# Kernel optimization log

Measured on AMD Instinct MI355X. Metric: run time of the kernel, lower is better.

The kernel has to match this reference:

```python
"""Hybrid decoder layer: parallel head groups (Hymba style) of differential attention with ALiBi
and a short gated depthwise convolution mixer, sharing one pre-RMSNorm, one combined input
projection and one output projection, followed by a pre-RMSNorm SwiGLU FFN; 16 learned meta
tokens are prepended before the first layer and dropped after the final RMSNorm.

Inputs:  x (BATCH, SEQ, D_MODEL) float32, plus per-layer parameters stacked over DEPTH.
Output:  (BATCH, SEQ, D_MODEL).
"""
import math
import jax, jax.numpy as jnp
from jax import lax
import numpy as np

D_MODEL = 2048
BATCH = 8
SEQ = 2048
DEPTH = 1

N_META = 16
ATTN_WIDTH = D_MODEL // 2
CONV_WIDTH = D_MODEL - ATTN_WIDTH
N_ATTN_HEADS = 8
V_HEAD_DIM = ATTN_WIDTH // N_ATTN_HEADS
QK_HEAD_DIM = V_HEAD_DIM // 2
CONV_K = 3
QK_WIDTH = N_ATTN_HEADS * 2 * QK_HEAD_DIM
IN_WIDTH = 2 * QK_WIDTH + ATTN_WIDTH + 3 * CONV_WIDTH
D_FF = int(math.ceil(8 * D_MODEL / 3 / 256) * 256)
Q_BLOCK = 128
NORM_EPS = 1e-6
HEAD_NORM_EPS = 1e-5


def rmsnorm(x, g, eps=NORM_EPS):
    xf = x.astype(jnp.float32)
    y = xf * lax.rsqrt(jnp.mean(xf * xf, axis=-1, keepdims=True) + eps)
    return (y * g.astype(jnp.float32)).astype(x.dtype)


def alibi_slopes(n_heads):
    return jnp.asarray(2.0 ** (-8.0 * (np.arange(n_heads) + 1) / n_heads), dtype=jnp.float32)


def diff_attention(q, k, v, lam, head_g, lambda_init):
    """q,k: (B,T,H,2,dk); v: (B,T,H,dv); lam scalar. Causal, ALiBi on both maps.
    Sweeps 128-query blocks over all keys. Returns (B,T,H*dv)."""
    b, t, h, _, dk = q.shape
    dv = v.shape[-1]
    n_blk = t // Q_BLOCK
    scale = 1.0 / math.sqrt(dk)
    slopes = alibi_slopes(h)
    kf = k.astype(jnp.float32)
    vf = v.astype(jnp.float32)
    kpos = jnp.arange(t)
    lam = lam.astype(jnp.float32)

    def block(i):
        start = i * Q_BLOCK
        qb = lax.dynamic_slice_in_dim(q, start, Q_BLOCK, axis=1).astype(jnp.float32)
        s = jnp.einsum('bqhmd,bkhmd->bhmqk', qb, kf) * scale
        qpos = start + jnp.arange(Q_BLOCK)
        dist = (qpos[:, None] - kpos[None, :]).astype(jnp.float32)
        bias = jnp.where(dist >= 0, -slopes[:, None, None] * dist, -jnp.inf)
        p = jax.nn.softmax(s + bias[None, :, None], axis=-1)
        w = p[:, :, 0] - lam * p[:, :, 1]
        return jnp.einsum('bhqk,bkhd->bqhd', w, vf)

    o = lax.map(block, jnp.arange(n_blk))
    o = jnp.transpose(o, (1, 0, 2, 3, 4)).reshape(b, t, h, dv)
    o = o * lax.rsqrt(jnp.mean(o * o, axis=-1, keepdims=True) + HEAD_NORM_EPS)
    o = o * head_g.astype(jnp.float32) * (1.0 - lambda_init)
    return o.reshape(b, t, h * dv).astype(v.dtype)


def short_gated_conv(bg, cg, hin, conv_w):
    """y = B * causal_depthwise_conv3(C * h). Inputs (B,T,W); conv_w (K,W)."""
    u = cg * hin
    t = u.shape[1]
    up = jnp.pad(u, ((0, 0), (CONV_K - 1, 0), (0, 0)))
    y = sum(up[:, j:j + t, :] * conv_w[j] for j in range(CONV_K))
    return bg * y


def setup_inputs(seed: int = 0) -> dict:
    key = jax.random.key(seed)
    ks = jax.random.split(key, 16)
    f32 = jnp.float32
    L, D = DEPTH, D_MODEL
    x = jax.random.normal(ks[0], (BATCH, SEQ, D), f32)
    meta = jax.random.normal(ks[1], (N_META, D), f32)
    norm1_g = 1.0 + 0.02 * jax.random.normal(ks[2], (L, D), f32)
    w_in = jax.random.normal(ks[3], (L, D, IN_WIDTH), f32) * D ** -0.5
    lambda_q1 = 0.1 * jax.random.normal(ks[4], (L, QK_HEAD_DIM), f32)
    lambda_k1 = 0.1 * jax.random.normal(ks[5], (L, QK_HEAD_DIM), f32)
    lambda_q2 = 0.1 * jax.random.normal(ks[6], (L, QK_HEAD_DIM), f32)
    lambda_k2 = 0.1 * jax.random.normal(ks[7], (L, QK_HEAD_DIM), f32)
    head_g = 1.0 + 0.02 * jax.random.normal(ks[8], (L, V_HEAD_DIM), f32)
    conv_w = jax.random.normal(ks[9], (L, CONV_K, CONV_WIDTH), f32) * CONV_K ** -0.5
    w_out = jax.random.normal(ks[10], (L, D, D), f32) * D ** -0.5
    norm2_g = 1.0 + 0.02 * jax.random.normal(ks[11], (L, D), f32)
    w_gate = jax.random.normal(ks[12], (L, D, D_FF), f32) * D ** -0.5
    w_up = jax.random.normal(ks[13], (L, D, D_FF), f32) * D ** -0.5
    w_down = jax.random.normal(ks[14], (L, D_FF, D), f32) * D_FF ** -0.5
    norm_f_g = 1.0 + 0.02 * jax.random.normal(ks[15], (D,), f32)
    return {"x": x, "meta": meta, "norm1_g": norm1_g, "w_in": w_in,
            "lambda_q1": lambda_q1, "lambda_k1": lambda_k1,
            "lambda_q2": lambda_q2, "lambda_k2": lambda_k2,
            "head_g": head_g, "conv_w": conv_w, "w_out": w_out,
            "norm2_g": norm2_g, "w_gate": w_gate, "w_up": w_up,
            "w_down": w_down, "norm_f_g": norm_f_g}


def reference(x, meta, norm1_g, w_in, lambda_q1, lambda_k1, lambda_q2, lambda_k2,
              head_g, conv_w, w_out, norm2_g, w_gate, w_up, w_down, norm_f_g):
    b, s, d = x.shape
    t = s + N_META
    t_pad = ((t + Q_BLOCK - 1) // Q_BLOCK) * Q_BLOCK
    h = jnp.concatenate([jnp.broadcast_to(meta[None].astype(x.dtype), (b, N_META, d)), x], axis=1)
    h = jnp.pad(h, ((0, 0), (0, t_pad - t), (0, 0)))
    splits = np.cumsum([QK_WIDTH, QK_WIDTH, ATTN_WIDTH, CONV_WIDTH, CONV_WIDTH]).tolist()

    for l in range(DEPTH):
        lambda_init = 0.8 - 0.6 * math.exp(-0.3 * l)
        a = rmsnorm(h, norm1_g[l])
        proj = a @ w_in[l]
        q, k, v, bg, cg, hin = jnp.split(proj, splits, axis=-1)
        q = q.reshape(b, t_pad, N_ATTN_HEADS, 2, QK_HEAD_DIM)
        k = k.reshape(b, t_pad, N_ATTN_HEADS, 2, QK_HEAD_DIM)
        v = v.reshape(b, t_pad, N_ATTN_HEADS, V_HEAD_DIM)
        lam = (jnp.exp(jnp.sum(lambda_q1[l].astype(jnp.float32) * lambda_k1[l].astype(jnp.float32)))
               - jnp.exp(jnp.sum(lambda_q2[l].astype(jnp.float32) * lambda_k2[l].astype(jnp.float32)))
               + lambda_init)
        attn_out = diff_attention(q, k, v, lam, head_g[l], lambda_init)
        conv_out = short_gated_conv(bg, cg, hin, conv_w[l])
        h = h + jnp.concatenate([attn_out, conv_out], axis=-1) @ w_out[l]
        f = rmsnorm(h, norm2_g[l])
        h = h + (jax.nn.silu(f @ w_gate[l]) * (f @ w_up[l])) @ w_down[l]

    out = rmsnorm(h, norm_f_g)
    return out[:, N_META:N_META + s, :]
```

## Files before the change

kernel.hip:

```cpp
#include <hip/hip_runtime.h>
#include <hip/hip_cooperative_groups.h>
#include <cstdio>
#include <cstdint>
#include <cmath>
namespace pg8 {
#define PG8_LAS __attribute__((address_space(3)))
typedef unsigned short bf16_t;
typedef short bf16x8 __attribute__((ext_vector_type(8)));
typedef float f32x4 __attribute__((ext_vector_type(4)));
typedef unsigned u32x4 __attribute__((ext_vector_type(4)));
constexpr int BM = 256, BK = 64, HALF = 128, HTB = HALF * BK * 2  , STAGE_BYTES = 8 * HTB, NXCD = 8, WGM = 8;

__host__ __device__ __forceinline__ int lds_byte(int r, int c) { const int st = (r >> 4) * 2 + (c >> 5), rr = r & 15, cc = c & 31, ob = rr * 64 + cc * 2; return st * 1024 + (ob ^ (((ob >> 9) & 1) << 5)); }
__host__ __device__ __forceinline__ void stage_rc(int b, int& R, int& C) { const int st = b / 1024, sb = b % 1024, swz = sb ^ (((sb >> 9) & 1) << 5); R = (st >> 1) * 16 + swz / 64; C = (st & 1) * 32 + (swz % 64) / 2; }
__host__ __device__ __forceinline__ int perm32(int rho) { const int n = rho >> 4, i = rho & 15; return 8 * (i >> 2) + 4 * n + (i & 3); }

struct Unit { int pm, pn; };
struct Gemm { const bf16_t* A; const bf16_t* Bt; int M, N, K; };

struct StaticOrder {
    int nM, nN, nwg, G, c;
    __host__ __device__ void init(int M, int N, int G_, int c_) { nM = M / BM; nN = N / BM; nwg = nM * nN; G = G_; c = c_; }
    __host__ __device__ bool next(int i, Unit& u) const {
        const long L = (long)i * G + c; if (L >= nwg) return false;
        int wgid = (int)L; { const int q = nwg / NXCD, r = nwg % NXCD, xcd = wgid % NXCD, off = wgid / NXCD; wgid = (xcd < r ? xcd * (q + 1) : r * (q + 1) + (xcd - r) * q) + off; }
        const int nig = WGM * nN, gid = wgid / nig, fm = gid * WGM, gsz = (nM - fm) < WGM ? (nM - fm) : WGM;
        u.pm = fm + ((wgid % nig) % gsz); u.pn = (wgid % nig) / gsz; return true;
    }
    __device__ __forceinline__ void a_ready(const Unit&) const {}
    __device__ __forceinline__ void done(const Unit&) const {}
};

__device__ __forceinline__ unsigned cvt_pk_bf16(float lo, float hi) { unsigned r; asm volatile("v_cvt_pk_bf16_f32 %0, %1, %2" : "=v"(r) : "v"(lo), "v"(hi)); return r; }
typedef float f32x2 __attribute__((ext_vector_type(2)));
struct EpiProj {
    static constexpr bool PERM = true, AFTER_DRAIN = false;
    bf16_t* O; float qscale;
    __device__ __forceinline__ void operator()(const f32x4 (&acc)[2][2][4][2], const Unit& u, int wr, int wc, int fr, int fq) const {
        const int row0 = u.pm * BM + wr * 64 + fr; const int colt = u.pn * BM;
        const float sc = (colt < 1024) ? qscale : 1.f;
        const int col0 = colt + wc * 32 + 8 * fq;
#pragma unroll
        for (int ai = 0; ai < 2; ++ai)
#pragma unroll
            for (int m = 0; m < 4; ++m) { bf16_t* rowp = O + (size_t)(row0 + ai * HALF + m * 16) * 6144 + col0;
#pragma unroll
                for (int bj = 0; bj < 2; ++bj) { const f32x4 v0 = acc[ai][bj][m][0] * sc, v1 = acc[ai][bj][m][1] * sc;
                    u32x4 w; w.x = cvt_pk_bf16(v0[0], v0[1]); w.y = cvt_pk_bf16(v0[2], v0[3]); w.z = cvt_pk_bf16(v1[0], v1[1]); w.w = cvt_pk_bf16(v1[2], v1[3]);
                    *(u32x4*)(rowp + bj * HALF) = w; } }
    }
};
template <bool WB> struct EpiRes {
    static constexpr bool PERM = true, AFTER_DRAIN = false;
    const float* X; float* H; bf16_t* Hb; float* ssq;
    __device__ __forceinline__ void operator()(const f32x4 (&acc)[2][2][4][2], const Unit& u, int wr, int wc, int fr, int fq) const {
        const int row0 = u.pm * BM + wr * 64 + fr; const int col0 = u.pn * BM + wc * 32 + 8 * fq;
#pragma unroll
        for (int ai = 0; ai < 2; ++ai)
#pragma unroll
            for (int m = 0; m < 4; ++m) { const int row = row0 + ai * HALF + m * 16; float ss = 0.f;
#pragma unroll
                for (int bj = 0; bj < 2; ++bj) { const size_t off = (size_t)row * 2048 + col0 + bj * HALF;
                    const f32x4 x0 = *(const f32x4*)(X + off), x1 = *(const f32x4*)(X + off + 4);
                    const f32x4 v0 = acc[ai][bj][m][0] + x0, v1 = acc[ai][bj][m][1] + x1;
                    *(f32x4*)(H + off) = v0; *(f32x4*)(H + off + 4) = v1;
                    if (WB) { u32x4 w; w.x = cvt_pk_bf16(v0[0], v0[1]); w.y = cvt_pk_bf16(v0[2], v0[3]); w.z = cvt_pk_bf16(v1[0], v1[1]); w.w = cvt_pk_bf16(v1[2], v1[3]); *(u32x4*)(Hb + off) = w; }
                    ss += (v0[0] * v0[0] + v0[1] * v0[1]) + (v0[2] * v0[2] + v0[3] * v0[3]) + (v1[0] * v1[0] + v1[1] * v1[1]) + (v1[2] * v1[2] + v1[3] * v1[3]); }
                ss += __shfl_xor(ss, 16); ss += __shfl_xor(ss, 32);
                if (fq == 0) atomicAdd(ssq + row, ss); }
    }
};
struct EpiGU {
    static constexpr bool PERM = true, AFTER_DRAIN = false;
    bf16_t* O; const float* ssq;
    __device__ __forceinline__ void operator()(const f32x4 (&acc)[2][2][4][2], const Unit& u, int wr, int wc, int fr, int fq) const {
        const int row0 = u.pm * BM + wr * 64 + fr; const int col0 = u.pn * HALF + wc * 32 + 8 * fq;
#pragma unroll
        for (int ai = 0; ai < 2; ++ai)
#pragma unroll
            for (int m = 0; m < 4; ++m) { const int row = row0 + ai * HALF + m * 16;
                const float rs = __builtin_amdgcn_rsqf(ssq[row] * (1.0f / 2048.0f) + 1e-6f);
                float a[8];
#pragma unroll
                for (int n = 0; n < 2; ++n)
#pragma unroll
                    for (int e = 0; e < 4; ++e) { const float g = acc[ai][0][m][n][e] * rs, up = acc[ai][1][m][n][e] * rs;
                        a[n * 4 + e] = g * __builtin_amdgcn_rcpf(1.0f + __builtin_amdgcn_exp2f(-1.4426950408889634f * g)) * up; }
                u32x4 w; w.x = cvt_pk_bf16(a[0], a[1]); w.y = cvt_pk_bf16(a[2], a[3]); w.z = cvt_pk_bf16(a[4], a[5]); w.w = cvt_pk_bf16(a[6], a[7]);
                *(u32x4*)(O + (size_t)row * 5632 + col0) = w; }
    }
};
template <class Epi, class Sched, bool ALIGN_EPI = false, bool SP2 = false>
__device__ __forceinline__ void gemm_phase(PG8_LAS unsigned char* lds, const Gemm g, const Sched& S, const Epi& E) {
    const int tid = threadIdx.x, wid = __builtin_amdgcn_readfirstlane(tid >> 6), lane = tid & 63, wr = wid >> 2, wc = wid & 3, fr = lane & 15, fq = lane >> 4;
    const int K = g.K, nt = K / BK;
    unsigned voffA[2], voffB[2];
#pragma unroll
    for (int i = 0; i < 2; ++i) { int R, C; stage_rc(tid * 16 + i * 8192, R, C); const int Rb = Epi::PERM ? ((R & ~31) + perm32(R & 31)) : R;
        voffA[i] = (unsigned)(R * K + C) * 2u; voffB[i] = (unsigned)(Rb * K + C) * 2u; }
    const size_t kstep = (size_t)(BK * 2);
    const size_t hstep = (size_t)HALF * K * 2;
    const size_t tstep = 2 * hstep;
    const unsigned ldsw = (unsigned)wid * 1024u;
    const int aoff = lds_byte(wr * 64 + fr, fq * 8), boff = lds_byte(wc * 32 + fr, fq * 8);
#define PG8_SA(b, h) (((b) * 2 + (h)) * HTB)
#define PG8_SB(b, h) ((4 + (b) * 2 + (h)) * HTB)
#define PG8_STAGE(bufoff, gbase, voff) do { _Pragma("unroll") for (int _i = 0; _i < 2; ++_i) \
        __builtin_amdgcn_global_load_lds((const unsigned*)((const char*)(gbase) + (voff)[_i]), (PG8_LAS unsigned*)(lds + (bufoff) + ldsw + _i * 8192), 16, 0, 0); } while (0)
#define PG8_LDA(dst, b, h) do { _Pragma("unroll") for (int m = 0; m < 4; ++m) _Pragma("unroll") for (int k = 0; k < 2; ++k) dst[m][k] = *(const PG8_LAS bf16x8*)(lds + PG8_SA(b, h) + aoff + m * 2048 + k * 1024); } while (0)
#define PG8_LDB(dst, b, h) do { _Pragma("unroll") for (int n = 0; n < 2; ++n) _Pragma("unroll") for (int k = 0; k < 2; ++k) dst[n][k] = *(const PG8_LAS bf16x8*)(lds + PG8_SB(b, h) + boff + n * 2048 + k * 1024); } while (0)
#define PG8_MMA(ai, bj, At, Bt) do { __builtin_amdgcn_s_setprio(1); _Pragma("unroll") for (int m = 0; m < 4; ++m) _Pragma("unroll") for (int n = 0; n < 2; ++n) _Pragma("unroll") for (int k = 0; k < 2; ++k) \
        acc[ai][bj][m][n] = __builtin_amdgcn_mfma_f32_16x16x32_bf16(Bt[n][k], At[m][k], acc[ai][bj][m][n], 0, 0, 0); __builtin_amdgcn_s_setprio(0); } while (0)
#define PG8_WAIT_V(n) asm volatile("s_waitcnt vmcnt(" #n ")" ::: "memory")
#define PG8_WAIT_L(n) asm volatile("s_waitcnt lgkmcnt(" #n ")" ::: "memory")
#define PG8_BAR __builtin_amdgcn_s_barrier()
#define PG8_SCHED __builtin_amdgcn_sched_barrier(0)
    Unit cur, nxt; int ui = 0;
    if (!S.next(0, cur)) return;
    f32x4 acc[2][2][4][2];
#pragma unroll
    for (int a = 0; a < 2; ++a)
#pragma unroll
        for (int b = 0; b < 2; ++b)
#pragma unroll
            for (int m = 0; m < 4; ++m)
#pragma unroll
                for (int n = 0; n < 2; ++n) acc[a][b][m][n] = (f32x4){0.f, 0.f, 0.f, 0.f};
    bf16x8 At[4][2], B0[2][2], B1[2][2];
    const char* cA = (const char*)g.A + (size_t)cur.pm * tstep; const char* cB = (const char*)g.Bt + (size_t)cur.pn * tstep;
    S.a_ready(cur);
    if constexpr (SP2) {
        PG8_STAGE(PG8_SB(0, 0), cB, voffB); PG8_STAGE(PG8_SB(0, 1), cB + hstep, voffB); PG8_STAGE(PG8_SA(0, 0), cA, voffA); PG8_STAGE(PG8_SA(0, 1), cA + hstep, voffA);
        if (wr == 1) PG8_BAR;
        PG8_WAIT_V(2); PG8_BAR;
        PG8_STAGE(PG8_SB(1, 0), cB + kstep, voffB); PG8_STAGE(PG8_SA(1, 0), cA + kstep, voffA); PG8_STAGE(PG8_SB(1, 1), cB + hstep + kstep, voffB);
        PG8_WAIT_V(6); PG8_BAR;
    } else {
        PG8_STAGE(PG8_SB(0, 0), cB, voffB); PG8_STAGE(PG8_SA(0, 0), cA, voffA); PG8_STAGE(PG8_SB(0, 1), cB + hstep, voffB); PG8_STAGE(PG8_SA(0, 1), cA + hstep, voffA);
        if (wr == 1) PG8_BAR;
        PG8_WAIT_V(4); PG8_BAR;
        PG8_STAGE(PG8_SB(1, 0), cB + kstep, voffB); PG8_STAGE(PG8_SA(1, 0), cA + kstep, voffA); PG8_STAGE(PG8_SB(1, 1), cB + hstep + kstep, voffB);
        PG8_WAIT_V(6); PG8_BAR;
    }
    for (;;) {
        const bool has_next = S.next(ui + 1, nxt);
        const char* nA = has_next ? (const char*)g.A + (size_t)nxt.pm * tstep : cA; const char* nB = has_next ? (const char*)g.Bt + (size_t)nxt.pn * tstep : cB;
        for (int t = 0; t < nt; t += 2) {
            const bool last = (t == nt - 2);
            const char* a1 = cA + (size_t)(t + 1) * kstep;
// ... 140 lines not shown
#pragma unroll
                for (int r = 0; r < 16; ++r) { const int kp = 64 * j + crow(r, hi); if (kp > qp) s0[r] = -INFINITY; if (kp + 32 > qp) s1[r] = -INFINITY; }
            }
            float mt = fmaxf(s0[0], s1[0]);
#pragma unroll
            for (int r = 1; r < 16; ++r) mt = fmaxf(mt, fmaxf(s0[r], s1[r]));
            mt = swap_max(mt);
            if (__any(mt > mref + THR)) {
                const float mnew = fmaxf(mref, mt);
                const float alpha = __builtin_amdgcn_exp2f(mref - mnew);
                lsum *= alpha;
#pragma unroll
                for (int c = 0; c < 4; ++c)
#pragma unroll
                    for (int r = 0; r < 16; ++r) O[c][r] *= alpha;
                mref = mnew;
            }
            float ps = 0.f;
#pragma unroll
            for (int r = 0; r < 16; ++r) { s0[r] = __builtin_amdgcn_exp2f(s0[r] - mref); s1[r] = __builtin_amdgcn_exp2f(s1[r] - mref); ps += s0[r] + s1[r]; }
            lsum += ps;
            bf16x8 pf[4];
#pragma unroll
            for (int s = 0; s < 4; ++s) { u32x4 w;
                if (s < 2) { w.x = cvtpk(s0[8 * s + 0], s0[8 * s + 1]); w.y = cvtpk(s0[8 * s + 2], s0[8 * s + 3]); w.z = cvtpk(s0[8 * s + 4], s0[8 * s + 5]); w.w = cvtpk(s0[8 * s + 6], s0[8 * s + 7]); }
                else { w.x = cvtpk(s1[8 * s - 16], s1[8 * s - 15]); w.y = cvtpk(s1[8 * s - 14], s1[8 * s - 13]); w.z = cvtpk(s1[8 * s - 12], s1[8 * s - 11]); w.w = cvtpk(s1[8 * s - 10], s1[8 * s - 9]); }
                pf[s] = __builtin_bit_cast(bf16x8, w); }
            AT_LAS const unsigned char* vb = lds + 32768 + buf * 16384;
#pragma unroll
            for (int s = 0; s < 4; ++s)
#pragma unroll
                for (int c = 0; c < 4; ++c) {
                    const s16x4 lo = vtr(vb + (s >> 1) * 8192 + (s & 1) * 4096 + voff[0][c]);
                    const s16x4 hh = vtr(vb + (s >> 1) * 8192 + (s & 1) * 4096 + 2048 + voff[1][c]);
                    const bf16x8 vf = __builtin_shufflevector(lo, hh, 0, 1, 2, 3, 4, 5, 6, 7);
                    O[c] = AT_MFMA(vf, pf[s], O[c]);
                }
        }
        if (j + 1 < NT) AT_STORET(buf ^ 1);
        __syncthreads();
    }
    lsum = swap_add(lsum);
    const float inv = 1.0f / lsum;
    AT_LAS f32x4* xch = (AT_LAS f32x4*)(lds + qblk * 16384) + lane;
    if (map == 1) {
#pragma unroll
        for (int c = 0; c < 4; ++c)
#pragma unroll
            for (int g = 0; g < 4; ++g) xch[(c * 4 + g) * 64] = (f32x4){O[c][4 * g] * inv, O[c][4 * g + 1] * inv, O[c][4 * g + 2] * inv, O[c][4 * g + 3] * inv};
    }
    __syncthreads();
    if (map == 0) {
        float ms = 0.f;
#pragma unroll
        for (int c = 0; c < 4; ++c)
#pragma unroll
            for (int g = 0; g < 4; ++g) { const f32x4 o2 = xch[(c * 4 + g) * 64];
#pragma unroll
                for (int e = 0; e < 4; ++e) { const float o = O[c][4 * g + e] * inv - lam * o2[e]; O[c][4 * g + e] = o; ms += o * o; } }
        ms = swap_add(ms);
        const float rn = __builtin_amdgcn_rsqf(ms * (1.0f / 128.0f) + 1e-5f) * 0.8f;
        bf16_t* orow = cat + (size_t)qrow_g * 2048 + h * 128 + 4 * hi;
#pragma unroll
        for (int c = 0; c < 4; ++c)
#pragma unroll
            for (int g = 0; g < 4; ++g) { const f32x4 hg = *(const f32x4*)(head_g + 32 * c + 8 * g + 4 * hi);
                u32x2 w; w.x = cvtpk(O[c][4 * g] * rn * hg[0], O[c][4 * g + 1] * rn * hg[1]); w.y = cvtpk(O[c][4 * g + 2] * rn * hg[2], O[c][4 * g + 3] * rn * hg[3]);
                *(u32x2*)(orow + 32 * c + 8 * g) = w; }
    }
    __syncthreads();
#undef AT_LOADT
#undef AT_STORET
}
}

namespace cg = cooperative_groups;
#define GAS __attribute__((address_space(1)))
#define LAS __attribute__((address_space(3)))
typedef unsigned short bf16;
typedef unsigned v4u __attribute__((ext_vector_type(4)));
typedef unsigned v2u __attribute__((ext_vector_type(2)));
typedef float f32x4 __attribute__((ext_vector_type(4)));
constexpr int NWAVES = 8;
constexpr int BATCH = 8, SEQ = 2048, DM = 2048, M = BATCH * SEQ, NMETA = 16, INW = 6144, DFF = 5632, NGU = 2 * DFF;
constexpr float NORM_EPS = 1e-6f;
constexpr float C2 = 0.125f * 1.4426950408889634f;
constexpr size_t MiB = 1u << 20;
constexpr size_t WS_CTL = 0, CTL_ZERO_BYTES = 1 * MiB;
constexpr size_t WS_METAP = 1 * MiB;
constexpr size_t WS_MPART = 2 * MiB;
constexpr size_t WS_WIN = 6 * MiB, WS_WOUT = 30 * MiB, WS_WGU = 38 * MiB, WS_WDN = 82 * MiB;
constexpr size_t WS_A = 104 * MiB;
constexpr size_t WS_PROJ = 168 * MiB;
constexpr size_t WS_CAT = 360 * MiB, WS_END = 424 * MiB;
constexpr int LDS_BYTES = 147456;
constexpr int MP_KC = 8, MP_COLS = 5120;

__device__ __forceinline__ float wave_sum(float v) {
#pragma unroll
    for (int o = 1; o < 64; o <<= 1) v += __shfl_xor(v, o);
    return v;
}
__device__ __forceinline__ float bf2f(unsigned short h) { return __uint_as_float(((unsigned)h) << 16); }
#define LDS_WAIT() asm volatile("s_waitcnt lgkmcnt(0)" ::: "memory")

__device__ __forceinline__ void tr_item(const float* __restrict__ W, int N, int k0, int n0, const float* __restrict__ kscale, bf16* __restrict__ out, int out_ld, int out_row0, LAS float* scr, int lane) {
#pragma unroll 16
    for (int i = 0; i < 64; ++i) { float v = W[(size_t)(k0 + i) * N + n0 + lane]; if (kscale) v *= kscale[k0 + i]; scr[i * 65 + lane] = v; }
    LDS_WAIT(); asm volatile("" ::: "memory");
    const int c = lane & 7;
#pragma unroll
    for (int j = 0; j < 8; ++j) { const int n = (lane >> 3) + 8 * j; const LAS float* s = scr + (8 * c) * 65 + n;
        v4u o; o.x = pg8::cvt_pk_bf16(s[0 * 65], s[1 * 65]); o.y = pg8::cvt_pk_bf16(s[2 * 65], s[3 * 65]); o.z = pg8::cvt_pk_bf16(s[4 * 65], s[5 * 65]); o.w = pg8::cvt_pk_bf16(s[6 * 65], s[7 * 65]);
        *(v4u*)(out + (size_t)(out_row0 + n) * out_ld + k0 + 8 * c) = o; }
    LDS_WAIT(); asm volatile("" ::: "memory");
}

struct Args { const float* in[16]; float* out; unsigned char* ws; };

__global__ void __launch_bounds__(NWAVES * 64, 2) hymba_fwd(Args args) {
    extern __shared__ __attribute__((aligned(16))) unsigned char lds_raw[];
    cg::grid_group grid = cg::this_grid();
    LAS unsigned char* lds = (LAS unsigned char*)lds_raw;
    const int tid = threadIdx.x, lane = tid & 63, wave = __builtin_amdgcn_readfirstlane(tid >> 6);
    const int G = gridDim.x, bx = blockIdx.x;
    const int vcu = (G % 8 == 0) ? (bx % 8) * (G / 8) + bx / 8 : bx;
    const int gw = __builtin_amdgcn_readfirstlane(vcu * NWAVES + wave), NGW = G * NWAVES;
    unsigned char* ws = args.ws;
    const float* x = args.in[0]; const float* meta = args.in[1]; const float* g1 = args.in[2]; const float* w_in = args.in[3];
    const float* head_g = args.in[8]; const float* conv_w = args.in[9]; const float* w_out = args.in[10]; const float* g2 = args.in[11];
    const float* w_gate = args.in[12]; const float* w_up = args.in[13]; const float* w_down = args.in[14]; const float* gf = args.in[15];
    float* out = args.out;
    float* ssq1 = (float*)(ws + WS_CTL); float* ssq2 = ssq1 + M;
    bf16* metap = (bf16*)(ws + WS_METAP); float* mpart = (float*)(ws + WS_MPART);
    bf16* Win_t = (bf16*)(ws + WS_WIN); bf16* Wout_t = (bf16*)(ws + WS_WOUT); bf16* Wgu_t = (bf16*)(ws + WS_WGU); bf16* Wdn_t = (bf16*)(ws + WS_WDN);
    bf16* Abuf = (bf16*)(ws + WS_A); bf16* proj = (bf16*)(ws + WS_PROJ); bf16* act = (bf16*)(ws + WS_PROJ); bf16* cat = (bf16*)(ws + WS_CAT);

    {
        for (int task = gw; task < 80 * MP_KC; task += NGW) {
            const int cc = task % 80, kc = task / 80; const int col = 1024 + cc * 64 + lane;
            float acc[16];
#pragma unroll
            for (int r = 0; r < 16; ++r) acc[r] = 0.f;
#pragma unroll 4
            for (int k = kc * 256; k < kc * 256 + 256; ++k) { const float w = w_in[(size_t)k * INW + col] * g1[k];
#pragma unroll
                for (int r = 0; r < 16; ++r) acc[r] = fmaf(meta[r * DM + k], w, acc[r]); }
#pragma unroll
            for (int r = 0; r < 16; ++r) mpart[(size_t)(kc * 16 + r) * MP_COLS + cc * 64 + lane] = acc[r];
        }
        LAS float* scr = (LAS float*)(lds + wave * 16640);
        constexpr int I_IN = 32 * 96, I_OUT = 32 * 32, I_G = 32 * 88, I_D = 88 * 32, NITEMS = I_IN + I_OUT + 2 * I_G + I_D;
        for (int it = gw; it < NITEMS; it += NGW) {
            int r = it;
            if (r < I_IN) { tr_item(w_in, INW, 64 * (r / 96), 64 * (r % 96), nullptr, Win_t, DM, 64 * (r % 96), scr, lane); continue; } r -= I_IN;
            if (r < I_OUT) { tr_item(w_out, DM, 64 * (r / 32), 64 * (r % 32), nullptr, Wout_t, DM, 64 * (r % 32), scr, lane); continue; } r -= I_OUT;
            if (r < I_G) { const int n0 = 64 * (r % 88); tr_item(w_gate, DFF, 64 * (r / 88), n0, g2, Wgu_t, DM, 256 * (n0 / 128) + (n0 % 128), scr, lane); continue; } r -= I_G;
            if (r < I_G) { const int n0 = 64 * (r % 88); tr_item(w_up, DFF, 64 * (r / 88), n0, g2, Wgu_t, DM, 256 * (n0 / 128) + 128 + (n0 % 128), scr, lane); continue; } r -= I_G;
            tr_item(w_down, DM, 64 * (r / 32), 64 * (r % 32), nullptr, Wdn_t, DFF, 64 * (r % 32), scr, lane);
        }
        for (int m = gw; m < M; m += NGW) {
            const f32x4* xr = (const f32x4*)(x + (size_t)m * DM) + lane; f32x4 v[8]; float s = 0.f;
#pragma unroll
            for (int j = 0; j < 8; ++j) { v[j] = xr[64 * j]; s += (v[j].x * v[j].x + v[j].y * v[j].y) + (v[j].z * v[j].z + v[j].w * v[j].w); }
            const float rs = __builtin_amdgcn_rsqf(wave_sum(s) * (1.0f / DM) + NORM_EPS);
            v2u* o8 = (v2u*)(Abuf + (size_t)m * DM) + lane;
#pragma unroll
            for (int j = 0; j < 8; ++j) { const f32x4 g = ((const f32x4*)g1)[64 * j + lane]; v2u w; w.x = pg8::cvt_pk_bf16(v[j].x * rs * g.x, v[j].y * rs * g.y); w.y = pg8::cvt_pk_bf16(v[j].z * rs * g.z, v[j].w * rs * g.w); o8[64 * j] = w; }
        }
    }
    grid.sync();

    if (bx < 16) {
        const int r = bx; float s = 0.f;
        for (int k = lane; k < DM; k += 64) { const float v = meta[r * DM + k]; s += v * v; }
        const float rs = __builtin_amdgcn_rsqf(wave_sum(s) * (1.0f / DM) + NORM_EPS);
        for (int c = tid; c < MP_COLS; c += NWAVES * 64) { float a = 0.f;
#pragma unroll
            for (int kc = 0; kc < MP_KC; ++kc) a += mpart[(size_t)(kc * 16 + r) * MP_COLS + c];
            metap[(size_t)r * INW + 1024 + c] = (bf16)(pg8::cvt_pk_bf16(a * rs, 0.f) & 0xffffu); }
    }
    {
        pg8::Gemm g{Abuf, Win_t, M, INW, DM}; pg8::StaticOrder S; S.init(M, INW, G, bx);
        pg8::EpiProj E{proj, C2};
        pg8::gemm_phase<pg8::EpiProj, pg8::StaticOrder, true, true>(lds, g, S, E);
    }
    grid.sync();

    {
        float lam;
        { const float a = args.in[4][lane] * args.in[5][lane], c = args.in[6][lane] * args.in[7][lane];
          lam = __expf(wave_sum(a)) - __expf(wave_sum(c)) + 0.2f; }
        for (int pi = vcu; pi < 512; pi += G) {
            const int bh = pi >> 3, s = pi & 7;
            at::attn_unit(lds, proj, metap, cat, head_g, bh >> 3, bh & 7, 15 - s, lam);
            at::attn_unit(lds, proj, metap, cat, head_g, bh >> 3, bh & 7, s, lam);
        }
        for (int idx = vcu * (NWAVES * 64) + tid; idx < M * 128; idx += G * NWAVES * 64) {
            const int row = idx >> 7, c8 = (idx & 127) * 8, s = row & (SEQ - 1);
            const bf16* r0 = proj + (size_t)row * INW;
            const bf16* r1 = s >= 1 ? r0 - INW : metap + (size_t)15 * INW;
            const bf16* r2 = s >= 2 ? r0 - 2 * INW : metap + (size_t)(14 + s) * INW;
            const v4u bgv = *(const v4u*)(r0 + 3072 + c8), c0v = *(const v4u*)(r0 + 4096 + c8), h0v = *(const v4u*)(r0 + 5120 + c8);
            const v4u c1v = *(const v4u*)(r1 + 4096 + c8), h1v = *(const v4u*)(r1 + 5120 + c8), c2v = *(const v4u*)(r2 + 4096 + c8), h2v = *(const v4u*)(r2 + 5120 + c8);
            float y[8];
#pragma unroll
            for (int e = 0; e < 8; ++e) {
                const int w = e >> 1, sh = (e & 1) * 16;
                const float bg = __uint_as_float((bgv[w] >> sh) << 16), u0 = __uint_as_float((c0v[w] >> sh) << 16) * __uint_as_float((h0v[w] >> sh) << 16);
                const float u1 = __uint_as_float((c1v[w] >> sh) << 16) * __uint_as_float((h1v[w] >> sh) << 16), u2 = __uint_as_float((c2v[w] >> sh) << 16) * __uint_as_float((h2v[w] >> sh) << 16);
                y[e] = bg * (conv_w[c8 + e] * u2 + conv_w[1024 + c8 + e] * u1 + conv_w[2048 + c8 + e] * u0);
            }
            v4u o; o.x = pg8::cvt_pk_bf16(y[0], y[1]); o.y = pg8::cvt_pk_bf16(y[2], y[3]); o.z = pg8::cvt_pk_bf16(y[4], y[5]); o.w = pg8::cvt_pk_bf16(y[6], y[7]);
            *(v4u*)(cat + (size_t)row * DM + 1024 + c8) = o;
        }
    }
    grid.sync();

    {
        pg8::Gemm g{cat, Wout_t, M, DM, DM}; pg8::StaticOrder S; S.init(M, DM, G, bx);
        pg8::EpiRes<true> E{x, out, Abuf, ssq1};
        pg8::gemm_phase<pg8::EpiRes<true>, pg8::StaticOrder, true, true>(lds, g, S, E);
    }
    grid.sync();

    {
        pg8::Gemm g{Abuf, Wgu_t, M, NGU, DM}; pg8::StaticOrder S; S.init(M, NGU, G, bx);
        pg8::EpiGU E{act, ssq1};
        pg8::gemm_phase<pg8::EpiGU, pg8::StaticOrder, true, true>(lds, g, S, E);
    }
    grid.sync();

    {
        pg8::Gemm g{act, Wdn_t, M, DM, DFF}; pg8::StaticOrder S; S.init(M, DM, G, bx);
        pg8::EpiRes<false> E{out, out, nullptr, ssq2};
        pg8::gemm_phase<pg8::EpiRes<false>, pg8::StaticOrder, true, true>(lds, g, S, E);
    }
    grid.sync();

    for (int m = gw; m < M; m += NGW) {
        const float rs = __builtin_amdgcn_rsqf(ssq2[m] * (1.0f / DM) + NORM_EPS);
        f32x4* o = (f32x4*)(out + (size_t)m * DM) + lane;
#pragma unroll
        for (int j = 0; j < 8; ++j) { const f32x4 g = ((const f32x4*)gf)[64 * j + lane]; f32x4 v = o[64 * j]; v.x *= rs * g.x; v.y *= rs * g.y; v.z *= rs * g.z; v.w *= rs * g.w; o[64 * j] = v; }
    }
}

extern "C" void kernel_launch(void* const* d_in, const int* in_sizes, int n_in, void* d_out, int out_size, void* d_ws, size_t ws_size, hipStream_t stream) {
    static int grid_blocks = 0;
    if (grid_blocks == 0) {
        if (n_in != 16 || in_sizes[0] != M * DM || out_size != M * DM || ws_size < WS_END) { fprintf(stderr, "kernel_launch: unexpected shapes (n_in %d, in0 %d, out %d, ws %zu)\n", n_in, n_in > 0 ? in_sizes[0] : -1, out_size, ws_size); grid_blocks = -1; return; }
        int dev = 0, cus = 0, per_cu = 0;
        (void)hipGetDevice(&dev); (void)hipDeviceGetAttribute(&cus, hipDeviceAttributeMultiprocessorCount, dev);
        if (hipFuncSetAttribute((const void*)hymba_fwd, hipFuncAttributeMaxDynamicSharedMemorySize, LDS_BYTES) != hipSuccess) fprintf(stderr, "kernel_launch: hipFuncSetAttribute failed\n");
        if (hipOccupancyMaxActiveBlocksPerMultiprocessor(&per_cu, (const void*)hymba_fwd, NWAVES * 64, LDS_BYTES) != hipSuccess || per_cu < 1) { fprintf(stderr, "kernel_launch: occupancy query gave %d\n", per_cu); per_cu = 1; }
        (void)hipGetLastError();
        grid_blocks = cus * per_cu;
    }
    if (grid_blocks < 0) return;
    (void)hipMemsetAsync((char*)d_ws + WS_CTL, 0, CTL_ZERO_BYTES, stream);
    Args a{};
    for (int i = 0; i < 16; ++i) a.in[i] = (const float*)d_in[i];
    a.out = (float*)d_out; a.ws = (unsigned char*)d_ws;
    void* kargs[] = {&a};
    hipError_t e = hipLaunchCooperativeKernel((const void*)hymba_fwd, dim3(grid_blocks), dim3(NWAVES * 64), kargs, LDS_BYTES, stream);
    if (e != hipSuccess) fprintf(stderr, "cooperative launch failed: %s (grid %d)\n", hipGetErrorString(e), grid_blocks);
}
```

Before: 2.029 ms.

## Replace grid syncs with XCD-hierarchical barrier and keep residual stream in bf16

Adds a two-level barrier that first counts blocks per XCD, then across XCDs, and uses it in place of cooperative grid.sync for most phase boundaries. The residual stream after the attention output projection is now kept only in bf16 (Abuf) rather than fp32, and the down-projection epilogue reads it and writes bf16 into the cat buffer. The final norm then reads bf16 and writes fp32 with nontemporal stores. Residual loads are prefetched into registers before use. It also adds compile-time DUP_* macros for debug duplication, all off by default. Together these cut barrier latency and residual memory traffic, at the cost of lower residual precision and a custom barrier with spin-timeout escape paths.

```diff
diff --git a/kernel.hip b/kernel.hip
--- a/kernel.hip
+++ b/kernel.hip
@@ -19,11 +19,11 @@
 struct Gemm { const bf16_t* A; const bf16_t* Bt; int M, N, K; };
 
 struct StaticOrder {
-    int nM, nN, nwg, G, c;
+    int nM, nN, nwg, G, c, reps = 1;
     __host__ __device__ void init(int M, int N, int G_, int c_) { nM = M / BM; nN = N / BM; nwg = nM * nN; G = G_; c = c_; }
     __host__ __device__ bool next(int i, Unit& u) const {
-        const long L = (long)i * G + c; if (L >= nwg) return false;
-        int wgid = (int)L; { const int q = nwg / NXCD, r = nwg % NXCD, xcd = wgid % NXCD, off = wgid / NXCD; wgid = (xcd < r ? xcd * (q + 1) : r * (q + 1) + (xcd - r) * q) + off; }
+        const long L = (long)i * G + c; if (L >= (long)nwg * reps) return false;
+        int wgid = (int)(L % nwg); { const int q = nwg / NXCD, r = nwg % NXCD, xcd = wgid % NXCD, off = wgid / NXCD; wgid = (xcd < r ? xcd * (q + 1) : r * (q + 1) + (xcd - r) * q) + off; }
         const int nig = WGM * nN, gid = wgid / nig, fm = gid * WGM, gsz = (nM - fm) < WGM ? (nM - fm) : WGM;
         u.pm = fm + ((wgid % nig) % gsz); u.pn = (wgid % nig) / gsz; return true;
     }
@@ -50,21 +50,55 @@
                     *(u32x4*)(rowp + bj * HALF) = w; } }
     }
 };
-template <bool WB> struct EpiRes {
+struct EpiRes1 {
     static constexpr bool PERM = true, AFTER_DRAIN = false;
-    const float* X; float* H; bf16_t* Hb; float* ssq;
+    const float* __restrict__ X; bf16_t* __restrict__ Hb; float* __restrict__ ssq;
     __device__ __forceinline__ void operator()(const f32x4 (&acc)[2][2][4][2], const Unit& u, int wr, int wc, int fr, int fq) const {
         const int row0 = u.pm * BM + wr * 64 + fr; const int col0 = u.pn * BM + wc * 32 + 8 * fq;
 #pragma unroll
+        for (int ai = 0; ai < 2; ++ai) {
+            f32x4 pre[4][2][2];
+#pragma unroll
+            for (int m = 0; m < 4; ++m)
+#pragma unroll
+                for (int bj = 0; bj < 2; ++bj) { const size_t off = (size_t)(row0 + ai * HALF + m * 16) * 2048 + col0 + bj * HALF;
+                    pre[m][bj][0] = __builtin_nontemporal_load((const f32x4*)(X + off)); pre[m][bj][1] = __builtin_nontemporal_load((const f32x4*)(X + off + 4)); }
+            asm volatile("" ::: "memory");
+#pragma unroll
+            for (int m = 0; m < 4; ++m) { const int row = row0 + ai * HALF + m * 16; float ss = 0.f;
+#pragma unroll
+                for (int bj = 0; bj < 2; ++bj) { const size_t off = (size_t)row * 2048 + col0 + bj * HALF;
+                    const f32x4 v0 = acc[ai][bj][m][0] + pre[m][bj][0], v1 = acc[ai][bj][m][1] + pre[m][bj][1];
+                    u32x4 w; w.x = cvt_pk_bf16(v0[0], v0[1]); w.y = cvt_pk_bf16(v0[2], v0[3]); w.z = cvt_pk_bf16(v1[0], v1[1]); w.w = cvt_pk_bf16(v1[2], v1[3]); *(u32x4*)(Hb + off) = w;
+                    ss += (v0[0] * v0[0] + v0[1] * v0[1]) + (v0[2] * v0[2] + v0[3] * v0[3]) + (v1[0] * v1[0] + v1[1] * v1[1]) + (v1[2] * v1[2] + v1[3] * v1[3]); }
+                ss += __shfl_xor(ss, 16); ss += __shfl_xor(ss, 32);
+                if (fq == 0) atomicAdd(ssq + row, ss); }
+        }
+    }
+};
+__device__ __forceinline__ float bflo(unsigned w) { return __uint_as_float(w << 16); }
+__device__ __forceinline__ float bfhi(unsigned w) { return __uint_as_float(w & 0xffff0000u); }
+struct EpiRes2 {
+    static constexpr bool PERM = true, AFTER_DRAIN = false;
+    const bf16_t* __restrict__ X; bf16_t* __restrict__ Hb; float* __restrict__ ssq;
+    __device__ __forceinline__ void operator()(const f32x4 (&acc)[2][2][4][2], const Unit& u, int wr, int wc, int fr, int fq) const {
+        const int row0 = u.pm * BM + wr * 64 + fr; const int col0 = u.pn * BM + wc * 32 + 8 * fq;
+        u32x4 pre[2][4][2];
+#pragma unroll
         for (int ai = 0; ai < 2; ++ai)
 #pragma unroll
+            for (int m = 0; m < 4; ++m)
+#pragma unroll
+                for (int bj = 0; bj < 2; ++bj) pre[ai][m][bj] = *(const u32x4*)(X + (size_t)(row0 + ai * HALF + m * 16) * 2048 + col0 + bj * HALF);
+        asm volatile("" ::: "memory");
+#pragma unroll
+        for (int ai = 0; ai < 2; ++ai)
+#pragma unroll
             for (int m = 0; m < 4; ++m) { const int row = row0 + ai * HALF + m * 16; float ss = 0.f;
 #pragma unroll
-                for (int bj = 0; bj < 2; ++bj) { const size_t off = (size_t)row * 2048 + col0 + bj * HALF;
-                    const f32x4 x0 = *(const f32x4*)(X + off), x1 = *(const f32x4*)(X + off + 4);
-                    const f32x4 v0 = acc[ai][bj][m][0] + x0, v1 = acc[ai][bj][m][1] + x1;
-                    *(f32x4*)(H + off) = v0; *(f32x4*)(H + off + 4) = v1;
-                    if (WB) { u32x4 w; w.x = cvt_pk_bf16(v0[0], v0[1]); w.y = cvt_pk_bf16(v0[2], v0[3]); w.z = cvt_pk_bf16(v1[0], v1[1]); w.w = cvt_pk_bf16(v1[2], v1[3]); *(u32x4*)(Hb + off) = w; }
+                for (int bj = 0; bj < 2; ++bj) { const size_t off = (size_t)row * 2048 + col0 + bj * HALF; const u32x4 xr = pre[ai][m][bj];
+                    const f32x4 v0 = acc[ai][bj][m][0] + (f32x4){bflo(xr.x), bfhi(xr.x), bflo(xr.y), bfhi(xr.y)}, v1 = acc[ai][bj][m][1] + (f32x4){bflo(xr.z), bfhi(xr.z), bflo(xr.w), bfhi(xr.w)};
+                    u32x4 w; w.x = cvt_pk_bf16(v0[0], v0[1]); w.y = cvt_pk_bf16(v0[2], v0[3]); w.z = cvt_pk_bf16(v1[0], v1[1]); w.w = cvt_pk_bf16(v1[2], v1[3]); *(u32x4*)(Hb + off) = w;
                     ss += (v0[0] * v0[0] + v0[1] * v0[1]) + (v0[2] * v0[2] + v0[3] * v0[3]) + (v1[0] * v1[0] + v1[1] * v1[1]) + (v1[2] * v1[2] + v1[3] * v1[3]); }
                 ss += __shfl_xor(ss, 16); ss += __shfl_xor(ss, 32);
                 if (fq == 0) atomicAdd(ssq + row, ss); }
@@ -371,11 +405,29 @@
 typedef unsigned v2u __attribute__((ext_vector_type(2)));
 typedef float f32x4 __attribute__((ext_vector_type(4)));
 constexpr int NWAVES = 8;
+#ifndef DUP_SYNC
+#define DUP_SYNC 0
+#endif
+#define GSYNC() do { grid.sync(); if (DUP_SYNC) grid.sync(); } while (0)
+#define XSYNC() do { xcd_barrier(xbar); if (DUP_SYNC) xcd_barrier(xbar); } while (0)
+#ifndef DUP_P0
+#define DUP_P0 0
+#endif
+#ifndef DUP_P1
+#define DUP_P1 0
+#endif
+#ifndef DUP_P2
+#define DUP_P2 0
+#endif
+#ifndef DUP_P4
+#define DUP_P4 0
+#endif
 constexpr int BATCH = 8, SEQ = 2048, DM = 2048, M = BATCH * SEQ, NMETA = 16, INW = 6144, DFF = 5632, NGU = 2 * DFF;
 constexpr float NORM_EPS = 1e-6f;
 constexpr float C2 = 0.125f * 1.4426950408889634f;
 constexpr size_t MiB = 1u << 20;
 constexpr size_t WS_CTL = 0, CTL_ZERO_BYTES = 1 * MiB;
+constexpr size_t WS_BAR = 256 * 1024;
 constexpr size_t WS_METAP = 1 * MiB;
 constexpr size_t WS_MPART = 2 * MiB;
 constexpr size_t WS_WIN = 6 * MiB, WS_WOUT = 30 * MiB, WS_WGU = 38 * MiB, WS_WDN = 82 * MiB;
@@ -405,6 +457,74 @@
     LDS_WAIT(); asm volatile("" ::: "memory");
 }
 
+#define XB_TMO      128
+#define XB_XCNT(j)  (256  + 64 * (j))
+#define XB_XSUB(j)  (1280 + 64 * (j))
+#define XB_XGEN(j)  (2304 + 64 * (j))
+#define XB_TOP      3328
+#define XB_TOPGEN   3392
+#define XCD_BAR_WORDS 3456
+#define XB_SPIN_CAP (1u << 18)
+
+__device__ __forceinline__ unsigned xb_ld(unsigned* p)              { return __hip_atomic_load(p, __ATOMIC_RELAXED, __HIP_MEMORY_SCOPE_AGENT); }
+__device__ __forceinline__ unsigned xb_add(unsigned* p, unsigned v) { return __hip_atomic_fetch_add(p, v, __ATOMIC_RELAXED, __HIP_MEMORY_SCOPE_AGENT); }
+__device__ __forceinline__ unsigned xb_xcc_id() { return (unsigned)__builtin_amdgcn_s_getreg((3 << 11) | 20) & 0xFu; }
+#define XB_SPIN(cond, bar) do { unsigned _sp = 0; while (cond) { __builtin_amdgcn_s_sleep(1); \
+    if ((++_sp & 255u) == 0u) { if (xb_ld(&(bar)[XB_TMO])) break; if (_sp > XB_SPIN_CAP) { atomicAdd(&(bar)[XB_TMO], 1u); break; } } } } while (0)
+
+struct XcdBarrier {
+    unsigned* bar; unsigned x;
+    volatile LAS unsigned* st;
+};
+
+__device__ __forceinline__ XcdBarrier xcd_barrier_post(unsigned* bar, volatile LAS unsigned* st) {
+    XcdBarrier b; b.bar = bar; b.x = xb_xcc_id(); b.st = st;
+    if (threadIdx.x == 0) (void)xb_add(&bar[XB_XCNT(b.x)], 1u);
+    return b;
+}
+__device__ __forceinline__ void xcd_barrier_complete(unsigned* bar, unsigned x, unsigned& nloc, unsigned& nx) {
+    const unsigned G = gridDim.x * gridDim.y * gridDim.z;
+    unsigned sum, cnt, mine, sp = 0u;
+    for (;;) {
+        sum = 0u; cnt = 0u; mine = 0u;
+#pragma unroll
+        for (unsigned j = 0; j < 16; ++j) { const unsigned c = xb_ld(&bar[XB_XCNT(j)]); sum += c; cnt += (c > 0u) ? 1u : 0u; mine = (j == x) ? c : mine; }
+        if (sum == G) break;
+        __builtin_amdgcn_s_sleep(1);
+        if ((++sp & 255u) == 0u) { if (xb_ld(&bar[XB_TMO])) break; if (sp > XB_SPIN_CAP) { atomicAdd(&bar[XB_TMO], 1u); break; } }
+    }
+    nloc = mine > 0u ? mine : 1u; nx = cnt > 0u ? cnt : 1u;
+}
+
+__device__ __forceinline__ void xcd_barrier(const XcdBarrier& b) {
+    asm volatile("s_waitcnt vmcnt(0)" ::: "memory");
+    __syncthreads();
+    if (threadIdx.x == 0) {
+        unsigned* bar = b.bar;
+        __builtin_amdgcn_s_waitcnt(0);
+        unsigned nloc = b.st[0], nx = b.st[1];
+        if (nloc == 0u) { xcd_barrier_complete(bar, b.x, nloc, nx); b.st[0] = nloc; b.st[1] = nx; }
+        const unsigned old = xb_add(&bar[XB_XSUB(b.x)], 1u);
+        const unsigned gen = old / nloc;
+        if (old + 1u == (gen + 1u) * nloc) {
+            __builtin_amdgcn_fence(__ATOMIC_RELEASE, "agent");
+            asm volatile("s_waitcnt vmcnt(0)" ::: "memory");
+            const unsigned og = xb_add(&bar[XB_TOP], 1u);
+            const unsigned tg = og / nx;
+            if (og + 1u == (tg + 1u) * nx) xb_add(&bar[XB_TOPGEN], 1u);
+            else XB_SPIN(xb_ld(&bar[XB_TOPGEN]) == tg, bar);
+            __builtin_amdgcn_fence(__ATOMIC_ACQUIRE, "agent");
+            xb_add(&bar[XB_XGEN(b.x)], 1u);
+            asm volatile("s_waitcnt vmcnt(0)" ::: "memory");
+        } else {
+            XB_SPIN(xb_ld(&bar[XB_XGEN(b.x)]) == gen, bar);
+            __builtin_amdgcn_fence(__ATOMIC_ACQUIRE, "agent");
+            asm volatile("s_waitcnt vmcnt(0)" ::: "memory");
+        }
+    }
+    __syncthreads();
+}
+
 struct Args { const float* in[16]; float* out; unsigned char* ws; };
 
 __global__ void __launch_bounds__(NWAVES * 64, 2) hymba_fwd(Args args) {
@@ -415,18 +535,38 @@
     const int G = gridDim.x, bx = blockIdx.x;
     const int vcu = (G % 8 == 0) ? (bx % 8) * (G / 8) + bx / 8 : bx;
     const int gw = __builtin_amdgcn_readfirstlane(vcu * NWAVES + wave), NGW = G * NWAVES;
-    unsigned char* ws = args.ws;
-    const float* x = args.in[0]; const float* meta = args.in[1]; const float* g1 = args.in[2]; const float* w_in = args.in[3];
-    const float* head_g = args.in[8]; const float* conv_w = args.in[9]; const float* w_out = args.in[10]; const float* g2 = args.in[11];
-    const float* w_gate = args.in[12]; const float* w_up = args.in[13]; const float* w_down = args.in[14]; const float* gf = args.in[15];
-    float* out = args.out;
-    float* ssq1 = (float*)(ws + WS_CTL); float* ssq2 = ssq1 + M;
-    bf16* metap = (bf16*)(ws + WS_METAP); float* mpart = (float*)(ws + WS_MPART);
-    bf16* Win_t = (bf16*)(ws + WS_WIN); bf16* Wout_t = (bf16*)(ws + WS_WOUT); bf16* Wgu_t = (bf16*)(ws + WS_WGU); bf16* Wdn_t = (bf16*)(ws + WS_WDN);
-    bf16* Abuf = (bf16*)(ws + WS_A); bf16* proj = (bf16*)(ws + WS_PROJ); bf16* act = (bf16*)(ws + WS_PROJ); bf16* cat = (bf16*)(ws + WS_CAT);
-
+    volatile LAS unsigned* bar_st = (volatile LAS unsigned*)(lds + 139264);
+    if (tid < 2) bar_st[tid] = 0u;
+    __syncthreads();
+    const XcdBarrier xbar = xcd_barrier_post((unsigned*)(args.ws + WS_BAR), bar_st);
+#define WSP (args.ws)
+#define XIN (args.in[0])
+#define meta (args.in[1])
+#define g1 (args.in[2])
+#define w_in (args.in[3])
+#define head_g (args.in[8])
+#define conv_w (args.in[9])
+#define w_out (args.in[10])
+#define g2 (args.in[11])
+#define w_gate (args.in[12])
+#define w_up (args.in[13])
+#define w_down (args.in[14])
+#define gf (args.in[15])
+#define OUTP (args.out)
+#define ssq1 ((float*)(WSP + WS_CTL))
+#define ssq2 (((float*)(WSP + WS_CTL)) + M)
+#define metap ((bf16*)(WSP + WS_METAP))
+#define mpart ((float*)(WSP + WS_MPART))
+#define Win_t ((bf16*)(WSP + WS_WIN))
+#define Wout_t ((bf16*)(WSP + WS_WOUT))
+#define Wgu_t ((bf16*)(WSP + WS_WGU))
+#define Wdn_t ((bf16*)(WSP + WS_WDN))
+#define Abuf ((bf16*)(WSP + WS_A))
+#define proj ((bf16*)(WSP + WS_PROJ))
+#define act ((bf16*)(WSP + WS_PROJ))
+#define cat ((bf16*)(WSP + WS_CAT))
     {
-        for (int task = gw; task < 80 * MP_KC; task += NGW) {
+        for (int task_ = gw; task_ < 80 * MP_KC * (1 + DUP_P0); task_ += NGW) { const int task = task_ % (80 * MP_KC);
             const int cc = task % 80, kc = task / 80; const int col = 1024 + cc * 64 + lane;
             float acc[16];
 #pragma unroll
@@ -440,16 +580,16 @@
         }
         LAS float* scr = (LAS float*)(lds + wave * 16640);
         constexpr int I_IN = 32 * 96, I_OUT = 32 * 32, I_G = 32 * 88, I_D = 88 * 32, NITEMS = I_IN + I_OUT + 2 * I_G + I_D;
-        for (int it = gw; it < NITEMS; it += NGW) {
-            int r = it;
+        for (int it = gw; it < NITEMS * (1 + DUP_P0); it += NGW) {
+            int r = it % NITEMS;
             if (r < I_IN) { tr_item(w_in, INW, 64 * (r / 96), 64 * (r % 96), nullptr, Win_t, DM, 64 * (r % 96), scr, lane); continue; } r -= I_IN;
             if (r < I_OUT) { tr_item(w_out, DM, 64 * (r / 32), 64 * (r % 32), nullptr, Wout_t, DM, 64 * (r % 32), scr, lane); continue; } r -= I_OUT;
             if (r < I_G) { const int n0 = 64 * (r % 88); tr_item(w_gate, DFF, 64 * (r / 88), n0, g2, Wgu_t, DM, 256 * (n0 / 128) + (n0 % 128), scr, lane); continue; } r -= I_G;
             if (r < I_G) { const int n0 = 64 * (r % 88); tr_item(w_up, DFF, 64 * (r / 88), n0, g2, Wgu_t, DM, 256 * (n0 / 128) + 128 + (n0 % 128), scr, lane); continue; } r -= I_G;
             tr_item(w_down, DM, 64 * (r / 32), 64 * (r % 32), nullptr, Wdn_t, DFF, 64 * (r % 32), scr, lane);
         }
-        for (int m = gw; m < M; m += NGW) {
-            const f32x4* xr = (const f32x4*)(x + (size_t)m * DM) + lane; f32x4 v[8]; float s = 0.f;
+        for (int m_ = gw; m_ < M * (1 + DUP_P0); m_ += NGW) { const int m = m_ % M;
+            const f32x4* xr = (const f32x4*)(XIN + (size_t)m * DM) + lane; f32x4 v[8]; float s = 0.f;
 #pragma unroll
             for (int j = 0; j < 8; ++j) { v[j] = xr[64 * j]; s += (v[j].x * v[j].x + v[j].y * v[j].y) + (v[j].z * v[j].z + v[j].w * v[j].w); }
             const float rs = __builtin_amdgcn_rsqf(wave_sum(s) * (1.0f / DM) + NORM_EPS);
@@ -458,7 +598,7 @@
             for (int j = 0; j < 8; ++j) { const f32x4 g = ((const f32x4*)g1)[64 * j + lane]; v2u w; w.x = pg8::cvt_pk_bf16(v[j].x * rs * g.x, v[j].y * rs * g.y); w.y = pg8::cvt_pk_bf16(v[j].z * rs * g.z, v[j].w * rs * g.w); o8[64 * j] = w; }
         }
     }
-    grid.sync();
+    GSYNC();
 
     if (bx < 16) {
         const int r = bx; float s = 0.f;
@@ -470,22 +610,22 @@
             metap[(size_t)r * INW + 1024 + c] = (bf16)(pg8::cvt_pk_bf16(a * rs, 0.f) & 0xffffu); }
     }
     {
-        pg8::Gemm g{Abuf, Win_t, M, INW, DM}; pg8::StaticOrder S; S.init(M, INW, G, bx);
+        pg8::Gemm g{Abuf, Win_t, M, INW, DM}; pg8::StaticOrder S; S.init(M, INW, G, bx); S.reps = 1 + DUP_P1;
         pg8::EpiProj E{proj, C2};
         pg8::gemm_phase<pg8::EpiProj, pg8::StaticOrder, true, true>(lds, g, S, E);
     }
-    grid.sync();
+    XSYNC();
 
     {
         float lam;
         { const float a = args.in[4][lane] * args.in[5][lane], c = args.in[6][lane] * args.in[7][lane];
           lam = __expf(wave_sum(a)) - __expf(wave_sum(c)) + 0.2f; }
-        for (int pi = vcu; pi < 512; pi += G) {
+        for (int pi_ = vcu; pi_ < 512 * (1 + DUP_P2); pi_ += G) { const int pi = pi_ & 511;
             const int bh = pi >> 3, s = pi & 7;
             at::attn_unit(lds, proj, metap, cat, head_g, bh >> 3, bh & 7, 15 - s, lam);
             at::attn_unit(lds, proj, metap, cat, head_g, bh >> 3, bh & 7, s, lam);
         }
-        for (int idx = vcu * (NWAVES * 64) + tid; idx < M * 128; idx += G * NWAVES * 64) {
+        for (int idx_ = vcu * (NWAVES * 64) + tid; idx_ < M * 128 * (1 + DUP_P2); idx_ += G * NWAVES * 64) { const int idx = idx_ % (M * 128);
             const int row = idx >> 7, c8 = (idx & 127) * 8, s = row & (SEQ - 1);
             const bf16* r0 = proj + (size_t)row * INW;
             const bf16* r1 = s >= 1 ? r0 - INW : metap + (size_t)15 * INW;
@@ -504,36 +644,70 @@
             *(v4u*)(cat + (size_t)row * DM + 1024 + c8) = o;
         }
     }
-    grid.sync();
+    XSYNC();
 
     {
         pg8::Gemm g{cat, Wout_t, M, DM, DM}; pg8::StaticOrder S; S.init(M, DM, G, bx);
-        pg8::EpiRes<true> E{x, out, Abuf, ssq1};
-        pg8::gemm_phase<pg8::EpiRes<true>, pg8::StaticOrder, true, true>(lds, g, S, E);
-    }
-    grid.sync();
+        pg8::EpiRes1 E{XIN, Abuf, ssq1};
+        pg8::gemm_phase<pg8::EpiRes1, pg8::StaticOrder, true, true>(lds, g, S, E);
+    }
+    XSYNC();
 
     {
-        pg8::Gemm g{Abuf, Wgu_t, M, NGU, DM}; pg8::StaticOrder S; S.init(M, NGU, G, bx);
+        pg8::Gemm g{Abuf, Wgu_t, M, NGU, DM}; pg8::StaticOrder S; S.init(M, NGU, G, bx); S.reps = 1 + DUP_P4;
         pg8::EpiGU E{act, ssq1};
         pg8::gemm_phase<pg8::EpiGU, pg8::StaticOrder, true, true>(lds, g, S, E);
     }
-    grid.sync();
+    XSYNC();
 
     {
         pg8::Gemm g{act, Wdn_t, M, DM, DFF}; pg8::StaticOrder S; S.init(M, DM, G, bx);
-        pg8::EpiRes<false> E{out, out, nullptr, ssq2};
-        pg8::gemm_phase<pg8::EpiRes<false>, pg8::StaticOrder, true, true>(lds, g, S, E);
-    }
-    grid.sync();
+        pg8::EpiRes2 E{Abuf, cat, ssq2};
+        pg8::gemm_phase<pg8::EpiRes2, pg8::StaticOrder, true, true>(lds, g, S, E);
+    }
+    XSYNC();
 
     for (int m = gw; m < M; m += NGW) {
         const float rs = __builtin_amdgcn_rsqf(ssq2[m] * (1.0f / DM) + NORM_EPS);
-        f32x4* o = (f32x4*)(out + (size_t)m * DM) + lane;
-#pragma unroll
-        for (int j = 0; j < 8; ++j) { const f32x4 g = ((const f32x4*)gf)[64 * j + lane]; f32x4 v = o[64 * j]; v.x *= rs * g.x; v.y *= rs * g.y; v.z *= rs * g.z; v.w *= rs * g.w; o[64 * j] = v; }
-    }
-}
+        const v4u* hr = (const v4u*)(cat + (size_t)m * DM) + lane;
+        f32x4* o = (f32x4*)(OUTP + (size_t)m * DM);
+        v4u hv[4];
+#pragma unroll
+        for (int j = 0; j < 4; ++j) hv[j] = hr[64 * j];
+#pragma unroll
+        for (int j = 0; j < 4; ++j) { const int c8 = (64 * j + lane) * 2; const f32x4 ga = ((const f32x4*)gf)[c8], gb = ((const f32x4*)gf)[c8 + 1];
+            f32x4 va, vb; va.x = pg8::bflo(hv[j].x) * rs * ga.x; va.y = pg8::bfhi(hv[j].x) * rs * ga.y; va.z = pg8::bflo(hv[j].y) * rs * ga.z; va.w = pg8::bfhi(hv[j].y) * rs * ga.w;
+            vb.x = pg8::bflo(hv[j].z) * rs * gb.x; vb.y = pg8::bfhi(hv[j].z) * rs * gb.y; vb.z = pg8::bflo(hv[j].w) * rs * gb.z; vb.w = pg8::bfhi(hv[j].w) * rs * gb.w;
+            __builtin_nontemporal_store(va, o + c8); __builtin_nontemporal_store(vb, o + c8 + 1); }
+    }
+}
+
+#undef WSP
+#undef XIN
+#undef meta
+#undef g1
+#undef w_in
+#undef head_g
+#undef conv_w
+#undef w_out
+#undef g2
+#undef w_gate
+#undef w_up
+#undef w_down
+#undef gf
+#undef OUTP
+#undef ssq1
+#undef ssq2
+#undef metap
+#undef mpart
+#undef Win_t
+#undef Wout_t
+#undef Wgu_t
+#undef Wdn_t
+#undef Abuf
+#undef proj
+#undef act
+#undef cat
 
 extern "C" void kernel_launch(void* const* d_in, const int* in_sizes, int n_in, void* d_out, int out_size, void* d_ws, size_t ws_size, hipStream_t stream) {
     static int grid_blocks = 0;
```

Measured after the change: 1.851 ms. 8.8% less time.
